# Performance work log

Measured on AMD Instinct MI355X. Metric: run time of the kernel, lower is better.

The kernel has to match this reference:

```python
import jax, jax.numpy as jnp
from jax import lax
import numpy as np

D_MODEL = 1024
BATCH = 16
SEQ = 2048
DEPTH = 1
DEC_BATCH = 128
DEC_SEQ = 8
PAST_LEN = 16384

PLE_DIM = 256
D_FF = 2816
NORM_EPS = 1e-6
GDN_HEADS = 4
GDN_DK = 128
GDN_DV = 128
GDN_CONV = 4
GDN_CHUNK = 64
SWA_HEADS = 8
SWA_KV_HEADS = 2
SWA_HD = 64
WINDOW = 128
ROT_DIM = SWA_HD // 4
ROPE_THETA = 500000.0

GDN_QK_W = GDN_HEADS * GDN_DK
GDN_V_W = GDN_HEADS * GDN_DV
GDN_CONV_W = 2 * GDN_QK_W + GDN_V_W
SWA_Q_W = SWA_HEADS * SWA_HD
SWA_KV_W = SWA_KV_HEADS * SWA_HD
MIX_W = GDN_V_W + SWA_Q_W
IN_SIZES = (GDN_CONV_W, GDN_V_W, GDN_HEADS, GDN_HEADS, SWA_Q_W, SWA_KV_W, SWA_KV_W)
IN_W = sum(IN_SIZES)


def rmsnorm(x, g):
    xf = x.astype(jnp.float32)
    xf = xf * lax.rsqrt(jnp.mean(xf * xf, axis=-1, keepdims=True) + NORM_EPS)
    return (xf * g.astype(jnp.float32)).astype(x.dtype)


def swiglu(x, w_gu, w_down):
    gate, up = jnp.split(x @ w_gu, 2, axis=-1)
    return (jax.nn.silu(gate) * up) @ w_down


def l2norm(x):
    return x * lax.rsqrt(jnp.sum(x * x, axis=-1, keepdims=True) + 1e-6)


def causal_conv(x, buf, w):
    T = x.shape[1]
    full = jnp.concatenate([buf.astype(x.dtype), x], axis=1)
    out = full[:, 0:T] * w[0]
    for j in range(1, GDN_CONV):
        out = out + full[:, j:j + T] * w[j]
    return jax.nn.silu(out), full[:, -(GDN_CONV - 1):]


def rope_partial(x, pos):
    half = ROT_DIM // 2
    inv = ROPE_THETA ** (-jnp.arange(half, dtype=jnp.float32) * 2.0 / ROT_DIM)
    ang = pos.astype(jnp.float32)[:, None] * inv[None, :]
    cos = jnp.cos(ang)[None, :, None, :]
    sin = jnp.sin(ang)[None, :, None, :]
    xf = x.astype(jnp.float32)
    x1 = xf[..., :half]
    x2 = xf[..., half:ROT_DIM]
    out = jnp.concatenate([x1 * cos - x2 * sin, x2 * cos + x1 * sin, xf[..., ROT_DIM:]], axis=-1)
    return out.astype(x.dtype)


def sink_softmax(s, mask, sinks):
    s = jnp.where(mask, s, -jnp.inf)
    sk = sinks.astype(jnp.float32).reshape(SWA_KV_HEADS, SWA_HEADS // SWA_KV_HEADS)[:, :, None, None]
    m = jnp.maximum(jnp.max(s, axis=-1, keepdims=True), sk)
    p = jnp.exp(s - m)
    return p / (jnp.sum(p, axis=-1, keepdims=True) + jnp.exp(sk - m))


def swa_prompt(q, k, v, sinks):
    B, T = q.shape[:2]
    G = SWA_HEADS // SWA_KV_HEADS
    NB = T // WINDOW
    qb = q.reshape(B, NB, WINDOW, SWA_KV_HEADS, G, SWA_HD)
    pad = ((0, 0), (WINDOW, 0), (0, 0), (0, 0))
    kp = jnp.pad(k, pad).reshape(B, NB + 1, WINDOW, SWA_KV_HEADS, SWA_HD)
    vp = jnp.pad(v, pad).reshape(B, NB + 1, WINDOW, SWA_KV_HEADS, SWA_HD)
    kk = jnp.concatenate([kp[:, :-1], kp[:, 1:]], axis=2)
    vv = jnp.concatenate([vp[:, :-1], vp[:, 1:]], axis=2)
    s = jnp.einsum('bnqkgd,bnskd->bnkgqs', qb, kk, preferred_element_type=jnp.float32) * (SWA_HD ** -0.5)
    blk = jnp.arange(NB)[:, None] * WINDOW
    qpos = blk + jnp.arange(WINDOW)[None, :]
    kpos = blk - WINDOW + jnp.arange(2 * WINDOW)[None, :]
    diff = qpos[:, :, None] - kpos[:, None, :]
    mask = (diff >= 0) & (diff < WINDOW) & (kpos[:, None, :] >= 0)
    p = sink_softmax(s, mask[:, None, None], sinks)
    o = jnp.einsum('bnkgqs,bnskd->bnqkgd', p.astype(vv.dtype), vv)
    return o.reshape(B, T, SWA_Q_W)


def swa_sample(q, k, v, k_buf, v_buf, sinks):
    B, T = q.shape[:2]
    G = SWA_HEADS // SWA_KV_HEADS
    wb = k_buf.shape[1]
    kk = jnp.concatenate([k_buf.astype(k.dtype), k], axis=1)
    vv = jnp.concatenate([v_buf.astype(v.dtype), v], axis=1)
    qg = q.reshape(B, T, SWA_KV_HEADS, G, SWA_HD)
    s = jnp.einsum('bqkgd,bskd->bkgqs', qg, kk, preferred_element_type=jnp.float32) * (SWA_HD ** -0.5)
    qpos = PAST_LEN + jnp.arange(T)
    kpos = jnp.concatenate([PAST_LEN - wb + jnp.arange(wb), qpos])
    diff = qpos[:, None] - kpos[None, :]
    mask = (diff >= 0) & (diff < WINDOW)
    p = sink_softmax(s, mask, sinks)
    o = jnp.einsum('bkgqs,bskd->bqkgd', p.astype(vv.dtype), vv)
    return o.reshape(B, T, SWA_Q_W), kk[:, -wb:], vv[:, -wb:]


def gated_delta_chunked(q, k, v, g, beta, S0):
    B, T, H, _ = q.shape
    dv = v.shape[-1]
    C = min(GDN_CHUNK, T)
    N = -(-T // C)
    pad = N * C - T

    def prep(x):
        x = jnp.pad(x, [(0, 0), (0, pad)] + [(0, 0)] * (x.ndim - 2))
        x = x.reshape((B, N, C) + x.shape[2:])
        return jnp.moveaxis(x, (1, 3), (0, 2))

    qc, kc, vc, gcs, bc = prep(q), prep(k), prep(v), prep(g), prep(beta)
    gc = jnp.cumsum(gcs, axis=-1)
    tri = jnp.tril(jnp.ones((C, C), bool))
    strict = jnp.tril(jnp.ones((C, C), bool), -1)
    decay = jnp.exp(jnp.where(tri, gc[..., :, None] - gc[..., None, :], -jnp.inf))
    kb = kc * bc[..., None]
    vb = vc * bc[..., None]
    A = jnp.where(strict, jnp.einsum('nbhid,nbhjd->nbhij', kb, kc) * decay, 0.0)
    Tm = A + jnp.eye(C, dtype=A.dtype)
    u = lax.linalg.triangular_solve(Tm, vb, left_side=True, lower=True)
    w = lax.linalg.triangular_solve(Tm, kb * jnp.exp(gc)[..., None], left_side=True, lower=True)
    qk = jnp.einsum('nbhid,nbhjd->nbhij', qc, kc) * decay
    glast = gc[..., -1]
    kdec = kc * jnp.exp(glast[..., None] - gc)[..., None]
    qdec = qc * jnp.exp(gc)[..., None]

    def step(S, xs):
        qd, kd, u_, w_, qk_, gl = xs
        v_new = u_ - jnp.einsum('bhcd,bhde->bhce', w_, S)
        o = jnp.einsum('bhcd,bhde->bhce', qd, S) + jnp.einsum('bhij,bhje->bhie', qk_, v_new)
        S = S * jnp.exp(gl)[..., None, None] + jnp.einsum('bhcd,bhce->bhde', kd, v_new)
        return S, o

    S, o = lax.scan(step, S0, (qdec, kdec, u, w, qk, glast))
    o = jnp.moveaxis(o, (0, 2), (1, 3)).reshape(B, N * C, H, dv)[:, :T]
    return o, S


def layer(x, p, lp, S0, conv_buf, kv_buf, pos0):
    B, T, _ = x.shape
    f32 = jnp.float32
    h = x + 0.5 * swiglu(rmsnorm(x, lp['norm_ffn1']), lp['ffn1_gu'], lp['ffn1_down'])
    n = rmsnorm(h, lp['norm_mix'])
    proj = n @ lp['w_in']
    qkv_pre, z, a, b, q_s, k_s, v_s = jnp.split(proj, np.cumsum(IN_SIZES)[:-1].tolist(), axis=-1)
    qkv, new_conv = causal_conv(qkv_pre, conv_buf, lp['conv_w'])
    qg, kg, vg = jnp.split(qkv.astype(f32), [GDN_QK_W, 2 * GDN_QK_W], axis=-1)
    qg = l2norm(qg.reshape(B, T, GDN_HEADS, GDN_DK)) * (GDN_DK ** -0.5)
    kg = l2norm(kg.reshape(B, T, GDN_HEADS, GDN_DK))
    vg = vg.reshape(B, T, GDN_HEADS, GDN_DV)
    gdec = -jnp.exp(lp['a_log'].astype(f32)) * jax.nn.softplus(a.astype(f32) + lp['dt_bias'].astype(f32))
    beta = jax.nn.sigmoid(b.astype(f32))
    o_g, S_new = gated_delta_chunked(qg, kg, vg, gdec, beta, S0.astype(f32))
    o_g = rmsnorm(o_g, lp['gdn_norm']) * jax.nn.silu(z.reshape(B, T, GDN_HEADS, GDN_DV).astype(f32))
    o_g = o_g.reshape(B, T, GDN_V_W).astype(x.dtype)
    pos = pos0 + jnp.arange(T)
    q_s = rope_partial(q_s.reshape(B, T, SWA_HEADS, SWA_HD), pos)
    k_s = rope_partial(k_s.reshape(B, T, SWA_KV_HEADS, SWA_HD), pos)
    v_s = v_s.reshape(B, T, SWA_KV_HEADS, SWA_HD)
    if kv_buf is None:
        o_s = swa_prompt(q_s, k_s, v_s, lp['sinks'])
        new_k, new_v = k_s[:, -WINDOW:], v_s[:, -WINDOW:]
    else:
        o_s, new_k, new_v = swa_sample(q_s, k_s, v_s, kv_buf[0], kv_buf[1], lp['sinks'])
    h = h + jnp.concatenate([o_g, o_s], axis=-1) @ lp['w_out']
    h = h + 0.5 * swiglu(rmsnorm(h, lp['norm_ffn2']), lp['ffn2_gu'], lp['ffn2_down'])
    h = h + jax.nn.sigmoid(rmsnorm(h, lp['norm_ple']) @ lp['ple_gate']) * (p @ lp['ple_proj'])
    return h, S_new.astype(S0.dtype), new_conv, new_k, new_v


def setup_inputs(seed: int = 0) -> dict:
    key = jax.random.key(seed)
    ks = jax.random.split(key, 32)
    f32 = jnp.float32

    def nrm(k, shape, scale):
        return jax.random.normal(k, shape, f32) * scale

    def gain(k, dim):
        return 1.0 + 0.02 * jax.random.normal(k, (DEPTH, dim), f32)

    wb = min(WINDOW, PAST_LEN)
    return {
        'x_prompt': nrm(ks[0], (BATCH, SEQ, D_MODEL), 1.0),
        'x_sample': nrm(ks[1], (DEC_BATCH, DEC_SEQ, D_MODEL), 1.0),
        'state_gdn': nrm(ks[2], (DEPTH, DEC_BATCH, GDN_HEADS, GDN_DK, GDN_DV), GDN_DK ** -0.5),
        'state_conv': nrm(ks[3], (DEPTH, DEC_BATCH, GDN_CONV - 1, GDN_CONV_W), 1.0),
        'cache_swa_k': nrm(ks[4], (DEPTH, DEC_BATCH, wb, SWA_KV_HEADS, SWA_HD), 1.0),
        'cache_swa_v': nrm(ks[5], (DEPTH, DEC_BATCH, wb, SWA_KV_HEADS, SWA_HD), 1.0),
        'p_prompt': nrm(ks[6], (DEPTH, BATCH, SEQ, PLE_DIM), 1.0),
        'p_sample': nrm(ks[7], (DEPTH, DEC_BATCH, DEC_SEQ, PLE_DIM), 1.0),
        'norm_ffn1': gain(ks[8], D_MODEL),
        'ffn1_gu': nrm(ks[9], (DEPTH, D_MODEL, 2 * D_FF), D_MODEL ** -0.5),
        'ffn1_down': nrm(ks[10], (DEPTH, D_FF, D_MODEL), D_FF ** -0.5),
        'norm_mix': gain(ks[11], D_MODEL),
        'w_in': nrm(ks[12], (DEPTH, D_MODEL, IN_W), D_MODEL ** -0.5),
        'conv_w': nrm(ks[13], (DEPTH, GDN_CONV, GDN_CONV_W), GDN_CONV ** -0.5),
        'a_log': jnp.log(jax.random.uniform(ks[14], (DEPTH, GDN_HEADS), f32, 1.0, 16.0)),
        'dt_bias': nrm(ks[15], (DEPTH, GDN_HEADS), 0.1),
        'gdn_norm': gain(ks[16], GDN_DV),
        'sinks': nrm(ks[17], (DEPTH, SWA_HEADS), 1.0),
        'w_out': nrm(ks[18], (DEPTH, MIX_W, D_MODEL), MIX_W ** -0.5),
        'norm_ffn2': gain(ks[19], D_MODEL),
        'ffn2_gu': nrm(ks[20], (DEPTH, D_MODEL, 2 * D_FF), D_MODEL ** -0.5),
        'ffn2_down': nrm(ks[21], (DEPTH, D_FF, D_MODEL), D_FF ** -0.5),
        'norm_ple': gain(ks[22], D_MODEL),
        'ple_proj': nrm(ks[23], (DEPTH, PLE_DIM, D_MODEL), PLE_DIM ** -0.5),
        'ple_gate': nrm(ks[24], (DEPTH, D_MODEL, D_MODEL), D_MODEL ** -0.5),
        'norm_final': 1.0 + 0.02 * jax.random.normal(ks[25], (D_MODEL,), f32),
    }


def reference(x_prompt, x_sample, state_gdn, state_conv, cache_swa_k, cache_swa_v, p_prompt, p_sample,
              norm_ffn1, ffn1_gu, ffn1_down, norm_mix, w_in, conv_w, a_log, dt_bias, gdn_norm, sinks,
# ... rest of the reference not shown
```

## Files before the change

kernel.hip:

```cpp
#include <hip/hip_runtime.h>
#include <hip/hip_cooperative_groups.h>
#include <cstdio>
#include <cstdint>
namespace cg = cooperative_groups;
namespace pg8 {
#define PG8_LAS __attribute__((address_space(3)))
typedef unsigned short bf16_t;
typedef short bf16x8 __attribute__((ext_vector_type(8)));
typedef float f32x4 __attribute__((ext_vector_type(4)));
typedef unsigned u32x4 __attribute__((ext_vector_type(4)));
constexpr int BM = 256, BK = 64, HALF = 128, HTB = HALF * BK * 2  , STAGE_BYTES = 8 * HTB, NXCD = 8, WGM = 8;

__host__ __device__ __forceinline__ int lds_byte(int r, int c) { const int st = (r >> 4) * 2 + (c >> 5), rr = r & 15, cc = c & 31, ob = rr * 64 + cc * 2; return st * 1024 + (ob ^ (((ob >> 9) & 1) << 5)); }
__host__ __device__ __forceinline__ void stage_rc(int b, int& R, int& C) { const int st = b / 1024, sb = b % 1024, swz = sb ^ (((sb >> 9) & 1) << 5); R = (st >> 1) * 16 + swz / 64; C = (st & 1) * 32 + (swz % 64) / 2; }
__host__ __device__ __forceinline__ int perm32(int rho) { const int n = rho >> 4, i = rho & 15; return 8 * (i >> 2) + 4 * n + (i & 3); }

struct Unit { int pm, pn; };
struct Gemm { const bf16_t* A; const bf16_t* Bt; int M, N, K; };

struct StaticOrder {
    int nM, nN, nwg, G, c;
    __host__ __device__ void init(int M, int N, int G_, int c_) { nM = M / BM; nN = N / BM; nwg = nM * nN; G = G_; c = c_; }
    __host__ __device__ bool next(int i, Unit& u) const {
        const long L = (long)i * G + c; if (L >= nwg) return false;
// ... 18 lines not shown
    const size_t kstep = (size_t)(BK * 2);
    const size_t hstep = (size_t)HALF * K * 2;
    const size_t tstep = 2 * hstep;
    const unsigned ldsw = (unsigned)wid * 1024u;
    const int aoff = lds_byte(wr * 64 + fr, fq * 8), boff = lds_byte(wc * 32 + fr, fq * 8);
#define PG8_SA(b, h) (((b) * 2 + (h)) * HTB)
#define PG8_SB(b, h) ((4 + (b) * 2 + (h)) * HTB)
#define PG8_STAGE(bufoff, gbase, voff) do { _Pragma("unroll") for (int _i = 0; _i < 2; ++_i) \
        __builtin_amdgcn_global_load_lds((const unsigned*)((const char*)(gbase) + (voff)[_i]), (PG8_LAS unsigned*)(lds + (bufoff) + ldsw + _i * 8192), 16, 0, 0); } while (0)
#define PG8_LDA(dst, b, h) do { _Pragma("unroll") for (int m = 0; m < 4; ++m) _Pragma("unroll") for (int k = 0; k < 2; ++k) dst[m][k] = *(const PG8_LAS bf16x8*)(lds + PG8_SA(b, h) + aoff + m * 2048 + k * 1024); } while (0)
#define PG8_LDB(dst, b, h) do { _Pragma("unroll") for (int n = 0; n < 2; ++n) _Pragma("unroll") for (int k = 0; k < 2; ++k) dst[n][k] = *(const PG8_LAS bf16x8*)(lds + PG8_SB(b, h) + boff + n * 2048 + k * 1024); } while (0)
#define PG8_MMA(ai, bj, At, Bt) do { __builtin_amdgcn_s_setprio(1); _Pragma("unroll") for (int m = 0; m < 4; ++m) _Pragma("unroll") for (int n = 0; n < 2; ++n) _Pragma("unroll") for (int k = 0; k < 2; ++k) \
        acc[ai][bj][m][n] = __builtin_amdgcn_mfma_f32_16x16x32_bf16(Bt[n][k], At[m][k], acc[ai][bj][m][n], 0, 0, 0); __builtin_amdgcn_s_setprio(0); } while (0)
#define PG8_WAIT_V(n) asm volatile("s_waitcnt vmcnt(" #n ")" ::: "memory")
#define PG8_WAIT_L(n) asm volatile("s_waitcnt lgkmcnt(" #n ")" ::: "memory")
#define PG8_BAR __builtin_amdgcn_s_barrier()
#define PG8_SCHED __builtin_amdgcn_sched_barrier(0)
    Unit cur, nxt; int ui = 0;
    if (!S.next(0, cur)) return;
    f32x4 acc[2][2][4][2];
#pragma unroll
    for (int a = 0; a < 2; ++a)
#pragma unroll
        for (int b = 0; b < 2; ++b)
#pragma unroll
            for (int m = 0; m < 4; ++m)
#pragma unroll
                for (int n = 0; n < 2; ++n) acc[a][b][m][n] = (f32x4){0.f, 0.f, 0.f, 0.f};
    bf16x8 At[4][2], B0[2][2], B1[2][2];
    const char* cA = (const char*)g.A + (size_t)cur.pm * tstep; const char* cB = (const char*)g.Bt + (size_t)cur.pn * tstep;
    S.a_ready(cur);
    if constexpr (SP2) {
        PG8_STAGE(PG8_SB(0, 0), cB, voffB); PG8_STAGE(PG8_SB(0, 1), cB + hstep, voffB); PG8_STAGE(PG8_SA(0, 0), cA, voffA); PG8_STAGE(PG8_SA(0, 1), cA + hstep, voffA);
        if (wr == 1) PG8_BAR;
        PG8_WAIT_V(2); PG8_BAR;
        PG8_STAGE(PG8_SB(1, 0), cB + kstep, voffB); PG8_STAGE(PG8_SA(1, 0), cA + kstep, voffA); PG8_STAGE(PG8_SB(1, 1), cB + hstep + kstep, voffB);
        PG8_WAIT_V(6); PG8_BAR;
    } else {
        PG8_STAGE(PG8_SB(0, 0), cB, voffB); PG8_STAGE(PG8_SA(0, 0), cA, voffA); PG8_STAGE(PG8_SB(0, 1), cB + hstep, voffB); PG8_STAGE(PG8_SA(0, 1), cA + hstep, voffA);
        if (wr == 1) PG8_BAR;
        PG8_WAIT_V(4); PG8_BAR;
        PG8_STAGE(PG8_SB(1, 0), cB + kstep, voffB); PG8_STAGE(PG8_SA(1, 0), cA + kstep, voffA); PG8_STAGE(PG8_SB(1, 1), cB + hstep + kstep, voffB);
        PG8_WAIT_V(6); PG8_BAR;
    }
    for (;;) {
        const bool has_next = S.next(ui + 1, nxt);
        const char* nA = has_next ? (const char*)g.A + (size_t)nxt.pm * tstep : cA; const char* nB = has_next ? (const char*)g.Bt + (size_t)nxt.pn * tstep : cB;
        for (int t = 0; t < nt; t += 2) {
            const bool last = (t == nt - 2);
            const char* a1 = cA + (size_t)(t + 1) * kstep;
            const char* a2 = last ? nA : cA + (size_t)(t + 2) * kstep; const char* b2 = last ? nB : cB + (size_t)(t + 2) * kstep;
            const char* a3 = a2 + kstep; const char* b3 = b2 + kstep;
            if (last && has_next) S.a_ready(nxt);
            if constexpr (SP2) {
            PG8_LDB(B0, 0, 0); PG8_LDB(B1, 0, 1); PG8_SCHED; PG8_LDA(At, 0, 0); PG8_STAGE(PG8_SA(1, 1), a1 + hstep, voffA);
            PG8_WAIT_V(8); PG8_WAIT_L(0); PG8_BAR; PG8_MMA(0, 0, At, B0); PG8_MMA(0, 1, At, B1); PG8_BAR; PG8_SCHED;
            PG8_LDA(At, 0, 1); PG8_STAGE(PG8_SB(0, 0), b2, voffB); PG8_STAGE(PG8_SB(0, 1), b2 + hstep, voffB); PG8_STAGE(PG8_SA(0, 0), a2, voffA);
            PG8_WAIT_V(8); PG8_WAIT_L(0); PG8_BAR; PG8_MMA(1, 0, At, B0); PG8_MMA(1, 1, At, B1); PG8_BAR; PG8_SCHED;
            PG8_LDB(B0, 1, 0); PG8_LDB(B1, 1, 1); PG8_SCHED; PG8_LDA(At, 1, 0); PG8_STAGE(PG8_SA(0, 1), a2 + hstep, voffA);
            PG8_WAIT_V(8); PG8_WAIT_L(0); PG8_BAR; PG8_MMA(0, 0, At, B0); PG8_MMA(0, 1, At, B1); PG8_BAR; PG8_SCHED;
            PG8_LDA(At, 1, 1); PG8_STAGE(PG8_SB(1, 0), b3, voffB); PG8_STAGE(PG8_SB(1, 1), b3 + hstep, voffB); PG8_STAGE(PG8_SA(1, 0), a3, voffA);
            PG8_WAIT_V(8); PG8_WAIT_L(0); PG8_BAR; PG8_MMA(1, 0, At, B0); PG8_MMA(1, 1, At, B1); PG8_BAR; PG8_SCHED;
            } else {
            PG8_LDB(B0, 0, 0); PG8_SCHED; PG8_LDA(At, 0, 0); PG8_STAGE(PG8_SA(1, 1), a1 + hstep, voffA);
            PG8_WAIT_L(8); PG8_BAR; PG8_WAIT_L(0); PG8_MMA(0, 0, At, B0); PG8_BAR; PG8_SCHED;
            PG8_LDB(B1, 0, 1); PG8_STAGE(PG8_SB(0, 0), b2, voffB);
            PG8_BAR; PG8_WAIT_L(0); PG8_MMA(0, 1, At, B1); PG8_BAR;
            PG8_LDA(At, 0, 1); PG8_STAGE(PG8_SA(0, 0), a2, voffA);
            PG8_BAR; PG8_WAIT_L(0); PG8_MMA(1, 0, At, B0); PG8_BAR; PG8_SCHED;
            PG8_STAGE(PG8_SB(0, 1), b2 + hstep, voffB);
            PG8_WAIT_V(6); PG8_BAR; PG8_MMA(1, 1, At, B1); PG8_BAR;
            PG8_LDB(B0, 1, 0); PG8_SCHED; PG8_LDA(At, 1, 0); PG8_STAGE(PG8_SA(0, 1), a2 + hstep, voffA);
            PG8_WAIT_L(8); PG8_BAR; PG8_WAIT_L(0); PG8_MMA(0, 0, At, B0); PG8_BAR; PG8_SCHED;
            PG8_LDB(B1, 1, 1); PG8_STAGE(PG8_SB(1, 0), b3, voffB);
            PG8_BAR; PG8_WAIT_L(0); PG8_MMA(0, 1, At, B1); PG8_BAR;
            PG8_LDA(At, 1, 1); PG8_STAGE(PG8_SA(1, 0), a3, voffA);
            PG8_BAR; PG8_WAIT_L(0); PG8_MMA(1, 0, At, B0); PG8_BAR; PG8_SCHED;
            PG8_STAGE(PG8_SB(1, 1), b3 + hstep, voffB);
            PG8_WAIT_V(6); PG8_BAR; PG8_MMA(1, 1, At, B1); PG8_BAR;
            }
        }
        if constexpr (ALIGN_EPI) { if (wr == 0) PG8_BAR; }
        if constexpr (!Epi::AFTER_DRAIN) { E(acc, cur, wr, wc, fr, fq); S.done(cur); }
        if (!has_next) break;
#pragma unroll
        for (int a = 0; a < 2; ++a)
#pragma unroll
            for (int b = 0; b < 2; ++b)
#pragma unroll
                for (int m = 0; m < 4; ++m)
#pragma unroll
                    for (int n = 0; n < 2; ++n) acc[a][b][m][n] = (f32x4){0.f, 0.f, 0.f, 0.f};
        cur = nxt; cA = nA; cB = nB; ++ui;
        if constexpr (ALIGN_EPI) { if (wr == 1) PG8_BAR; }
    }
    PG8_WAIT_V(0);
    if constexpr (!ALIGN_EPI) { if (wr == 0) PG8_BAR; }
    PG8_BAR;
    if constexpr (Epi::AFTER_DRAIN) { E.fused(acc, cur, wr, wc, fr, fq, lds, wid, lane); S.done(cur); }
#undef PG8_SA
#undef PG8_SB
#undef PG8_STAGE
#undef PG8_LDA
#undef PG8_LDB
#undef PG8_MMA
#undef PG8_WAIT_V
#undef PG8_WAIT_L
#undef PG8_BAR
#undef PG8_SCHED
}
}

#define LAS __attribute__((address_space(3)))
typedef unsigned short bf16_t;
typedef float f32x4 __attribute__((ext_vector_type(4)));
typedef unsigned u32x4 __attribute__((ext_vector_type(4)));
typedef unsigned u32x2 __attribute__((ext_vector_type(2)));
using pg8::cvt_pk_bf16;

constexpr int DM = 1024, TP = 2048, NBP = 16, NBS = 128, TS = 8;
constexpr int MP = NBP * TP, MS = NBS * TS, M = MP + MS;
constexpr int DFF = 2816, NGU = 2 * DFF, NINP = 3072, NIN = 2824, PLE = 256;
constexpr float EPS = 1e-6f;
constexpr int PAST = 16384;

constexpr size_t O_Y = 0;
constexpr size_t O_SGP = (size_t)M * DM;
constexpr size_t O_SCP = O_SGP + (size_t)NBP * 4 * 128 * 128;
constexpr size_t O_CKP = O_SCP + (size_t)NBP * 3 * 1536;
constexpr size_t O_CVP = O_CKP + (size_t)NBP * 128 * 128;
constexpr size_t O_SGS = O_CVP + (size_t)NBP * 128 * 128;
constexpr size_t O_SCS = O_SGS + (size_t)NBS * 4 * 128 * 128;
constexpr size_t O_CKS = O_SCS + (size_t)NBS * 3 * 1536;
constexpr size_t O_CVS = O_CKS + (size_t)NBS * 128 * 128;
constexpr size_t O_END = O_CVS + (size_t)NBS * 128 * 128;

constexpr size_t MiB = 1u << 20;
constexpr size_t WS_GU1 = 0, WS_D1 = 11 * MiB, WS_IN = 17 * MiB, WS_OUT = 23 * MiB, WS_GU2 = 25 * MiB, WS_D2 = 36 * MiB, WS_PG = 42 * MiB, WS_PPW = 44 * MiB;
constexpr size_t WS_HB = 48 * MiB;
constexpr size_t WS_QS = 48 * MiB, WS_KS = 81 * MiB, WS_VS = 90 * MiB;
constexpr size_t WS_ACT = 114 * MiB;
constexpr size_t WS_PROJ = 114 * MiB;
constexpr size_t WS_GQ = 312 * MiB, WS_GK = 345 * MiB, WS_GV = 378 * MiB;
constexpr size_t WS_PP = 312 * MiB;
constexpr size_t WS_MIX = 411 * MiB;
constexpr size_t WS_PB = 477 * MiB;
constexpr size_t WS_SS = 494 * MiB;
constexpr size_t WS_AB = 495 * MiB;
constexpr size_t WS_GD = 497 * MiB;
constexpr size_t WS_BT = 498 * MiB;
constexpr size_t WS_ROPE = 499 * MiB;
constexpr size_t WS_EGL = 499 * MiB + 512 * 1024;
constexpr size_t WS_CTR = 499 * MiB + 768 * 1024;
constexpr size_t WS_END = 500 * MiB;

constexpr int LDS_BYTES = 131072 + 2048;

struct Args { const float* in[26]; float* out; unsigned char* ws; int ph_lo, ph_hi; };
typedef __attribute__((address_space(4))) const Args CArgs;
__device__ __forceinline__ CArgs* get_args() {
    unsigned long long p = (unsigned long long)__builtin_amdgcn_kernarg_segment_ptr();
    unsigned l = (unsigned)p, h = (unsigned)(p >> 32);
    asm volatile("" : "+s"(l), "+s"(h));
    l = __builtin_amdgcn_readfirstlane(l); h = __builtin_amdgcn_readfirstlane(h);
    return (CArgs*)(((unsigned long long)h << 32) | l);
}


__device__ __forceinline__ float bf2f(unsigned b) { return __uint_as_float(b << 16); }
__device__ __forceinline__ float wave_sum(float v) {
#pragma unroll
    for (int o = 1; o < 64; o <<= 1) v += __shfl_xor(v, o);
    return v;
}
__device__ __forceinline__ float wave_max(float v) {
#pragma unroll
    for (int o = 1; o < 64; o <<= 1) v = fmaxf(v, __shfl_xor(v, o));
    return v;
}
template <int CTRL> __device__ __forceinline__ float dppf(float v) { return __int_as_float(__builtin_amdgcn_update_dpp(0, __float_as_int(v), CTRL, 0xf, 0xf, true)); }
__device__ __forceinline__ float reduce16(float v) {
    v += dppf<0xB1>(v); v += dppf<0x4E>(v); v += dppf<0x141>(v); v += dppf<0x140>(v); return v;
}
__device__ __forceinline__ void unpack8(const u32x4 r, float* x) {
    x[0] = bf2f(r.x & 0xffffu); x[1] = bf2f(r.x >> 16); x[2] = bf2f(r.y & 0xffffu); x[3] = bf2f(r.y >> 16);
    x[4] = bf2f(r.z & 0xffffu); x[5] = bf2f(r.z >> 16); x[6] = bf2f(r.w & 0xffffu); x[7] = bf2f(r.w >> 16);
}
__device__ __forceinline__ u32x4 pack8(const float* x) {
    u32x4 w; w.x = cvt_pk_bf16(x[0], x[1]); w.y = cvt_pk_bf16(x[2], x[3]); w.z = cvt_pk_bf16(x[4], x[5]); w.w = cvt_pk_bf16(x[6], x[7]); return w;
}
__device__ __forceinline__ float sigmoidf_(float x) { return 1.f / (1.f + __expf(-x)); }
#define LDS_WAIT() asm volatile("s_waitcnt lgkmcnt(0)" ::: "memory")

struct EpiSwiglu {
    static constexpr bool PERM = true, AFTER_DRAIN = false;
    bf16_t* O; const float* ss;
    __device__ __forceinline__ void operator()(const f32x4 (&acc)[2][2][4][2], const pg8::Unit& u, int wr, int wc, int fr, int fq) const {
        const int col0 = u.pn * 128 + wc * 32 + 8 * fq;
#pragma unroll
        for (int ai = 0; ai < 2; ++ai)
#pragma unroll
            for (int m = 0; m < 4; ++m) {
                const int row = u.pm * 256 + ai * 128 + wr * 64 + m * 16 + fr;
                const float rs = rsqrtf(ss[row] * (1.f / DM) + EPS);
                float a[8];
#pragma unroll
                for (int n = 0; n < 2; ++n)
#pragma unroll
                    for (int j = 0; j < 4; ++j) { const float g = acc[ai][0][m][n][j] * rs, up = acc[ai][1][m][n][j] * rs; a[4 * n + j] = g * sigmoidf_(g) * up; }
                *(u32x4*)(O + (size_t)row * DFF + col0) = pack8(a);
            }
    }
};
struct EpiProj {
    static constexpr bool PERM = true, AFTER_DRAIN = false;
    bf16_t* O; const float* ss; float* AB;
    __device__ __forceinline__ void operator()(const f32x4 (&acc)[2][2][4][2], const pg8::Unit& u, int wr, int wc, int fr, int fq) const {
#pragma unroll
        for (int ai = 0; ai < 2; ++ai)
#pragma unroll
            for (int m = 0; m < 4; ++m) {
                const int row = u.pm * 256 + ai * 128 + wr * 64 + m * 16 + fr;
                const float rs = rsqrtf(ss[row] * (1.f / DM) + EPS);
#pragma unroll
                for (int bj = 0; bj < 2; ++bj) {
                    float a[8];
#pragma unroll
                    for (int n = 0; n < 2; ++n)
#pragma unroll
                        for (int j = 0; j < 4; ++j) a[4 * n + j] = acc[ai][bj][m][n][j] * rs;
                    *(u32x4*)(O + (size_t)row * NINP + u.pn * 256 + bj * 128 + wc * 32 + 8 * fq) = pack8(a);
                    if (bj == 0 && u.pn == 11 && wc == 0 && fq == 0) {
                        *(f32x4*)(AB + (size_t)row * 8) = (f32x4){a[0], a[1], a[2], a[3]};
                        *(f32x4*)(AB + (size_t)row * 8 + 4) = (f32x4){a[4], a[5], a[6], a[7]};
                    }
                }
            }
    }
};
struct EpiPlain {
    static constexpr bool PERM = true, AFTER_DRAIN = false;
    bf16_t* O;
    __device__ __forceinline__ void operator()(const f32x4 (&acc)[2][2][4][2], const pg8::Unit& u, int wr, int wc, int fr, int fq) const {
#pragma unroll
        for (int ai = 0; ai < 2; ++ai)
#pragma unroll
            for (int m = 0; m < 4; ++m) {
                const int row = u.pm * 256 + ai * 128 + wr * 64 + m * 16 + fr;
#pragma unroll
                for (int bj = 0; bj < 2; ++bj) {
                    float a[8];
#pragma unroll
                    for (int n = 0; n < 2; ++n)
#pragma unroll
                        for (int j = 0; j < 4; ++j) a[4 * n + j] = acc[ai][bj][m][n][j];
                    *(u32x4*)(O + (size_t)row * DM + u.pn * 256 + bj * 128 + wc * 32 + 8 * fq) = pack8(a);
                }
            }
    }
};
struct EpiResid {
    static constexpr bool PERM = false, AFTER_DRAIN = false;
    const float* base0; const float* base1; float* out; bf16_t* outb; float* ss; float alpha;
    __device__ __forceinline__ void operator()(const f32x4 (&acc)[2][2][4][2], const pg8::Unit& u, int wr, int wc, int fr, int fq) const {
#pragma unroll
        for (int ai = 0; ai < 2; ++ai)
#pragma unroll
            for (int m = 0; m < 4; ++m) {
                const int row = u.pm * 256 + ai * 128 + wr * 64 + m * 16 + fr;
                const float* bp = row < MP ? base0 + (size_t)row * DM : base1 + (size_t)(row - MP) * DM;
                float sq = 0.f;
#pragma unroll
                for (int bj = 0; bj < 2; ++bj)
#pragma unroll
                    for (int n = 0; n < 2; ++n) {
                        const int c = u.pn * 256 + bj * 128 + wc * 32 + n * 16 + 4 * fq;
                        const f32x4 bv = *(const f32x4*)(bp + c);
                        const f32x4 v = bv + acc[ai][bj][m][n] * alpha;
                        *(f32x4*)(out + (size_t)row * DM + c) = v;
                        u32x2 w; w.x = cvt_pk_bf16(v[0], v[1]); w.y = cvt_pk_bf16(v[2], v[3]);
                        *(u32x2*)(outb + (size_t)row * DM + c) = w;
                        sq += (v[0] * v[0] + v[1] * v[1]) + (v[2] * v[2] + v[3] * v[3]);
                    }
                sq += __shfl_xor(sq, 16); sq += __shfl_xor(sq, 32);
                if (fq == 0) unsafeAtomicAdd(ss + row, sq);
                asm volatile("" ::: "memory");
            }
    }
};
struct EpiGate {
    static constexpr bool PERM = false, AFTER_DRAIN = false;
    float* h; const bf16_t* pp; const float* ss; float* ss2;
    __device__ __forceinline__ void operator()(const f32x4 (&acc)[2][2][4][2], const pg8::Unit& u, int wr, int wc, int fr, int fq) const {
#pragma unroll
        for (int ai = 0; ai < 2; ++ai)
#pragma unroll
            for (int m = 0; m < 4; ++m) {
                const int row = u.pm * 256 + ai * 128 + wr * 64 + m * 16 + fr;
                const float rs = rsqrtf(ss[row] * (1.f / DM) + EPS);
                float sq = 0.f;
#pragma unroll
                for (int bj = 0; bj < 2; ++bj)
#pragma unroll
                    for (int n = 0; n < 2; ++n) {
                        const int c = u.pn * 256 + bj * 128 + wc * 32 + n * 16 + 4 * fq;
                        const f32x4 hv = *(const f32x4*)(h + (size_t)row * DM + c);
                        const u32x2 pw = *(const u32x2*)(pp + (size_t)row * DM + c);
                        f32x4 v;
                        v[0] = hv[0] + sigmoidf_(acc[ai][bj][m][n][0] * rs) * bf2f(pw.x & 0xffffu);
// ... 625 lines not shown
            float mx = wave_max(fmaxf(s[0][hh], s[1][hh]));
            mx = fmaxf(mx, sk);
            const float e0 = __expf(s[0][hh] - mx), e1 = __expf(s[1][hh] - mx);
            const float den = wave_sum(e0 + e1) + __expf(sk - mx);
            const float inv = 1.f / den;
            p0[hh] = e0 * inv; p1[hh] = e1 * inv;
        }
        *(LAS f32x4*)(Pm + lane * 4) = p0; *(LAS f32x4*)(Pm + (lane + 64) * 4) = p1;
        LDS_WAIT();
        float o[4] = {0.f, 0.f, 0.f, 0.f};
#pragma unroll 8
        for (int jj = 0; jj < 128; ++jj) {
            const f32x4 pj = *(const LAS f32x4*)(Pm + jj * 4);
            const float v = Vf[(i + jj) * 68 + lane];
            o[0] += pj[0] * v; o[1] += pj[1] * v; o[2] += pj[2] * v; o[3] += pj[3] * v;
        }
#pragma unroll
        for (int hh = 0; hh < 4; ++hh) MIX[(size_t)row * 1024 + 512 + (kvh * 4 + hh) * 64 + lane] = (bf16_t)(cvt_pk_bf16(o[hh], 0.f) & 0xffffu);
        LDS_WAIT();
    }
}

__device__ __forceinline__ void swa_item_mfma(CArgs* a, LAS unsigned char* L, int it) {
    const int tid = threadIdx.x, w = __builtin_amdgcn_readfirstlane(tid >> 6), lane = tid & 63, fr = lane & 15, fq = lane >> 4;
    unsigned char* ws = a->ws;
    const bf16_t* QS = (const bf16_t*)(ws + WS_QS); const bf16_t* KS = (const bf16_t*)(ws + WS_KS); const bf16_t* VS = (const bf16_t*)(ws + WS_VS);
    bf16_t* MIX = (bf16_t*)(ws + WS_MIX);
    const bool samp = it >= 1024;
    int b, kvh, tq0, nq, row0;
    if (!samp) { b = it >> 6; const int rem = it & 63; kvh = rem & 1; tq0 = (rem >> 1) * 64; nq = 64; row0 = b * TP; }
    else { const int i2 = it - 1024; b = i2 >> 1; kvh = i2 & 1; tq0 = 0; nq = TS; row0 = MP + b * TS; }
    LAS unsigned char* Ks = L;
    LAS unsigned char* Vt = L + 208 * 144;
    __syncthreads();
    for (int e = tid; e < 208 * 8; e += 512) {
        const int j = e >> 3, d8 = (e & 7) * 8, p = tq0 - 127 + j;
        u32x4 kraw = {0u, 0u, 0u, 0u}, vraw = {0u, 0u, 0u, 0u};
        if (j < 127 + nq) {
            if (p >= 0) { const size_t o_ = (size_t)(row0 + p) * 128 + kvh * 64 + d8; kraw = *(const u32x4*)(KS + o_); vraw = *(const u32x4*)(VS + o_); }
            else if (samp) {
                const size_t o_ = ((size_t)b * 128 + (128 + p)) * 128 + kvh * 64 + d8;
                const f32x4 k0 = *(const f32x4*)(a->in[4] + o_), k1 = *(const f32x4*)(a->in[4] + o_ + 4), v0 = *(const f32x4*)(a->in[5] + o_), v1 = *(const f32x4*)(a->in[5] + o_ + 4);
                kraw.x = cvt_pk_bf16(k0[0], k0[1]); kraw.y = cvt_pk_bf16(k0[2], k0[3]); kraw.z = cvt_pk_bf16(k1[0], k1[1]); kraw.w = cvt_pk_bf16(k1[2], k1[3]);
                vraw.x = cvt_pk_bf16(v0[0], v0[1]); vraw.y = cvt_pk_bf16(v0[2], v0[3]); vraw.z = cvt_pk_bf16(v1[0], v1[1]); vraw.w = cvt_pk_bf16(v1[2], v1[3]);
            }
        }
        *(LAS u32x4*)(Ks + j * 144 + d8 * 2) = kraw;
        LAS unsigned char* vp = Vt + d8 * 432 + j * 2;
        *(LAS bf16_t*)(vp + 0 * 432) = (bf16_t)(vraw.x & 0xffffu); *(LAS bf16_t*)(vp + 1 * 432) = (bf16_t)(vraw.x >> 16);
        *(LAS bf16_t*)(vp + 2 * 432) = (bf16_t)(vraw.y & 0xffffu); *(LAS bf16_t*)(vp + 3 * 432) = (bf16_t)(vraw.y >> 16);
        *(LAS bf16_t*)(vp + 4 * 432) = (bf16_t)(vraw.z & 0xffffu); *(LAS bf16_t*)(vp + 5 * 432) = (bf16_t)(vraw.z >> 16);
        *(LAS bf16_t*)(vp + 6 * 432) = (bf16_t)(vraw.w & 0xffffu); *(LAS bf16_t*)(vp + 7 * 432) = (bf16_t)(vraw.w >> 16);
    }
    __syncthreads();
    const int head = kvh * 4 + (w & 3);
    const float sink = a->in[17][head];
    for (int qt = (w >> 2) * 2; qt < (w >> 2) * 2 + 2; ++qt) {
        const int ql0 = qt * 16;
        if (ql0 >= nq) break;
        const int ql = ql0 + fr, qrow = ql < nq ? ql : nq - 1;
        bf16x8 qB[2];
#pragma unroll
        for (int ks = 0; ks < 2; ++ks) qB[ks] = *(const bf16x8*)(QS + (size_t)(row0 + tq0 + qrow) * 512 + head * 64 + ks * 32 + fq * 8);
        f32x4 st[10];
#pragma unroll
        for (int t = 0; t < 10; ++t) {
            f32x4 acc = {0.f, 0.f, 0.f, 0.f};
#pragma unroll
            for (int ks = 0; ks < 2; ++ks) acc = MFMA16(*(const LAS bf16x8*)(Ks + (ql0 + 16 * t + fr) * 144 + (ks * 32 + fq * 8) * 2), qB[ks], acc);
            st[t] = acc;
        }
        float mx = sink;
#pragma unroll
        for (int t = 0; t < 10; ++t)
#pragma unroll
            for (int r = 0; r < 4; ++r) {
                const int j = ql0 + 16 * t + 4 * fq + r, diff = ql + 127 - j;
                const bool valid = diff >= 0 && diff < 128 && (samp || tq0 - 127 + j >= 0);
                st[t][r] = valid ? st[t][r] : -INFINITY;
                mx = fmaxf(mx, st[t][r]);
            }
        mx = fmaxf(mx, __shfl_xor(mx, 16)); mx = fmaxf(mx, __shfl_xor(mx, 32));
        float sum = 0.f;
#pragma unroll
        for (int t = 0; t < 10; ++t)
#pragma unroll
            for (int r = 0; r < 4; ++r) { const float p = __expf(st[t][r] - mx); st[t][r] = p; sum += p; }
        sum += __shfl_xor(sum, 16); sum += __shfl_xor(sum, 32);
        const float inv = 1.f / (sum + __expf(sink - mx));
        f32x4 oa[4];
#pragma unroll
        for (int mt = 0; mt < 4; ++mt) oa[mt] = (f32x4){0.f, 0.f, 0.f, 0.f};
#pragma unroll
        for (int s2 = 0; s2 < 5; ++s2) {
            u32x4 pw;
            pw.x = cvt_pk_bf16(st[2 * s2][0], st[2 * s2][1]); pw.y = cvt_pk_bf16(st[2 * s2][2], st[2 * s2][3]);
            pw.z = cvt_pk_bf16(st[2 * s2 + 1][0], st[2 * s2 + 1][1]); pw.w = cvt_pk_bf16(st[2 * s2 + 1][2], st[2 * s2 + 1][3]);
            const bf16x8 pB = __builtin_bit_cast(bf16x8, pw);
#pragma unroll
            for (int mt = 0; mt < 4; ++mt) {
                const LAS unsigned char* vp = Vt + (16 * mt + fr) * 432 + (ql0 + 32 * s2 + 4 * fq) * 2;
                const u32x2 v0 = *(const LAS u32x2*)vp, v1 = *(const LAS u32x2*)(vp + 32);
                u32x4 vw; vw.x = v0.x; vw.y = v0.y; vw.z = v1.x; vw.w = v1.y;
                oa[mt] = MFMA16(__builtin_bit_cast(bf16x8, vw), pB, oa[mt]);
            }
        }
        if (ql < nq) {
            bf16_t* dst = MIX + (size_t)(row0 + tq0 + ql) * 1024 + 512 + head * 64 + 4 * fq;
#pragma unroll
            for (int mt = 0; mt < 4; ++mt) {
                u32x2 ow; ow.x = cvt_pk_bf16(oa[mt][0] * inv, oa[mt][1] * inv); ow.y = cvt_pk_bf16(oa[mt][2] * inv, oa[mt][3] * inv);
                *(u32x2*)(dst + 16 * mt) = ow;
            }
        }
    }
}

__device__ __forceinline__ void p5b_finalize(CArgs* a) {
    const int tid = threadIdx.x, lane = tid & 63, wave = tid >> 6;
    unsigned char* ws = a->ws;
    const unsigned char* PROJb = ws + WS_PROJ; bf16_t* MIX = (bf16_t*)(ws + WS_MIX);
    const int gw = blockIdx.x * 8 + wave, NGW = gridDim.x * 8;
    const float* gn = a->in[16] + (lane & 15) * 8;
    const f32x4 g0 = *(const f32x4*)gn, g1 = *(const f32x4*)(gn + 4);
    for (int r = MP + gw; r < M; r += NGW) {
        const float* og = (const float*)(PROJb + (size_t)r * (NINP * 2)) + lane * 8;
        const f32x4 o0 = *(const f32x4*)og, o1 = *(const f32x4*)(og + 4);
        float z[8]; unpack8(*(const u32x4*)((const bf16_t*)(PROJb + (size_t)r * (NINP * 2)) + 1536 + lane * 8), z);
        float ssq = (o0[0] * o0[0] + o0[1] * o0[1]) + (o0[2] * o0[2] + o0[3] * o0[3]) + (o1[0] * o1[0] + o1[1] * o1[1]) + (o1[2] * o1[2] + o1[3] * o1[3]);
        ssq += __shfl_xor(ssq, 1); ssq += __shfl_xor(ssq, 2); ssq += __shfl_xor(ssq, 4); ssq += __shfl_xor(ssq, 8);
        const float rs = rsqrtf(ssq * (1.f / 128.f) + EPS);
        float x[8];
#pragma unroll
        for (int i = 0; i < 4; ++i) { x[i] = o0[i] * rs * g0[i] * (z[i] * sigmoidf_(z[i])); x[4 + i] = o1[i] * rs * g1[i] * (z[4 + i] * sigmoidf_(z[4 + i])); }
        *(u32x4*)(MIX + (size_t)r * 1024 + lane * 8) = pack8(x);
    }
}

__device__ __forceinline__ void p10_final(CArgs* a) {
    const int tid = threadIdx.x, lane = tid & 63, wave = tid >> 6;
    const float* SS5 = (const float*)(a->ws + WS_SS) + 4 * (size_t)M;
    const int gw = blockIdx.x * 8 + wave, NGW = gridDim.x * 8;
    f32x4 g[4];
#pragma unroll
    for (int j = 0; j < 4; ++j) g[j] = ((const f32x4*)a->in[25])[lane + 64 * j];
    for (int r = gw; r < M; r += NGW) {
        const float rs = rsqrtf(SS5[r] * (1.f / DM) + EPS);
        f32x4* y = (f32x4*)(a->out + O_Y + (size_t)r * DM);
#pragma unroll
        for (int j = 0; j < 4; ++j) { const f32x4 v = y[lane + 64 * j]; y[lane + 64 * j] = v * rs * g[j]; }
    }
}

constexpr int NPHASE = 13;
#ifndef PHMASK
#define PHMASK 0x1FFF
#endif
#ifndef DUP_MISC
#define DUP_MISC 1
#endif
__global__ void __launch_bounds__(512, 2) mk_fwd(Args a_by_value) {
    extern __shared__ __attribute__((aligned(16))) unsigned char lds_raw[];
    LAS unsigned char* L = (LAS unsigned char*)lds_raw;
    cg::grid_group grid = cg::this_grid();
    const int lo = get_args()->ph_lo, hi = get_args()->ph_hi, G = gridDim.x, bid = blockIdx.x;
#define IN(k) (((PHMASK >> (k)) & 1) && lo <= (k) && (k) < hi)
#define SEAM(k) do { if (IN(k) && IN((k) + 1)) grid.sync(); } while (0)
#define PH_ARGS() CArgs* a = get_args(); unsigned char* ws = a->ws; (void)ws
    if (IN(0)) { PH_ARGS(); for (int rep = 0; rep < DUP_MISC; ++rep) p0_prologue(a, L); } SEAM(0);
    if (IN(1)) {
        PH_ARGS(); float* SS = (float*)(ws + WS_SS);
        pg8::Gemm g{(const bf16_t*)(ws + WS_HB), (const bf16_t*)(ws + WS_GU1), M, NGU, DM}; pg8::StaticOrder S; S.init(M, NGU, G, bid);
        EpiSwiglu E{(bf16_t*)(ws + WS_ACT), SS};
#ifndef DUP_P1
#define DUP_P1 1
#endif
        for (int rep = 0; rep < DUP_P1; ++rep)
        pg8::gemm_phase<EpiSwiglu, pg8::StaticOrder, true, true>(L, g, S, E);
    } SEAM(1);
    if (IN(2)) {
        PH_ARGS(); float* SS = (float*)(ws + WS_SS);
        pg8::Gemm g{(const bf16_t*)(ws + WS_ACT), (const bf16_t*)(ws + WS_D1), M, DM, DFF}; pg8::StaticOrder S; S.init(M, DM, G, bid);
        EpiResid E{a->in[0], a->in[1], a->out + O_Y, (bf16_t*)(ws + WS_HB), SS + M, 0.5f};
        pg8::gemm_phase<EpiResid, pg8::StaticOrder, true, true>(L, g, S, E);
    } SEAM(2);
    if (IN(3)) {
        PH_ARGS(); float* SS = (float*)(ws + WS_SS);
        pg8::Gemm g{(const bf16_t*)(ws + WS_HB), (const bf16_t*)(ws + WS_IN), M, NINP, DM}; pg8::StaticOrder S; S.init(M, NINP, G, bid);
        EpiProj E{(bf16_t*)(ws + WS_PROJ), SS + M, (float*)(ws + WS_AB)};
        pg8::gemm_phase<EpiProj, pg8::StaticOrder, true, true>(L, g, S, E);
    } SEAM(3);
    if (IN(4)) { PH_ARGS(); for (int rep = 0; rep < DUP_MISC; ++rep) p4_mixprep(a); } SEAM(4);
    if (IN(5)) { PH_ARGS(); for (int pr = bid; pr < 1024; pr += G) gdn_chunk_prep(a, L, pr); } SEAM(5);
    if (IN(6)) {
        PH_ARGS();
        const int nded = G >= 128 ? 64 : 0;
        if (bid < nded) gdn_chunk_scan(a, L, bid);
        unsigned* ctr = (unsigned*)(ws + WS_CTR);
        LAS unsigned* wq = (LAS unsigned*)(L + 131072);
        const int nitems = (nded ? 0 : 64) + 2048 + 1280;
        for (;;) {
            __syncthreads();
            if (threadIdx.x == 0) *wq = __hip_atomic_fetch_add(ctr, 1u, __ATOMIC_RELAXED, __HIP_MEMORY_SCOPE_AGENT);
            __syncthreads();
            int it = (int)*wq;
            if (it >= nitems) break;
            if (!nded) { if (it < 64) { gdn_chunk_scan(a, L, it); continue; } it -= 64; }
            if (it < 1280) swa_item_mfma(a, L, it);
            else gdn_item(a, L, it - 1280, true);
        }
    } SEAM(6);
    if (IN(7)) { PH_ARGS(); p5b_finalize(a); } SEAM(7);
    if (IN(8)) {
        PH_ARGS(); float* SS = (float*)(ws + WS_SS); float* HF = a->out + O_Y;
        pg8::Gemm g{(const bf16_t*)(ws + WS_MIX), (const bf16_t*)(ws + WS_OUT), M, DM, DM}; pg8::StaticOrder S; S.init(M, DM, G, bid);
        EpiResid E{HF, HF + (size_t)MP * DM, HF, (bf16_t*)(ws + WS_HB), SS + 2 * M, 1.0f};
        pg8::gemm_phase<EpiResid, pg8::StaticOrder, true, true>(L, g, S, E);
    } SEAM(8);
    if (IN(9)) {
        PH_ARGS(); float* SS = (float*)(ws + WS_SS);
        pg8::Gemm g{(const bf16_t*)(ws + WS_HB), (const bf16_t*)(ws + WS_GU2), M, NGU, DM}; pg8::StaticOrder S; S.init(M, NGU, G, bid);
        EpiSwiglu E{(bf16_t*)(ws + WS_ACT), SS + 2 * M};
        pg8::gemm_phase<EpiSwiglu, pg8::StaticOrder, true, true>(L, g, S, E);
    } SEAM(9);
    if (IN(10)) {
        {
            PH_ARGS(); float* SS = (float*)(ws + WS_SS); float* HF = a->out + O_Y;
            pg8::Gemm g{(const bf16_t*)(ws + WS_ACT), (const bf16_t*)(ws + WS_D2), M, DM, DFF}; pg8::StaticOrder S; S.init(M, DM, G, bid);
            EpiResid E{HF, HF + (size_t)MP * DM, HF, (bf16_t*)(ws + WS_HB), SS + 3 * M, 0.5f};
            pg8::gemm_phase<EpiResid, pg8::StaticOrder, true, true>(L, g, S, E);
        }
        {
            PH_ARGS();
            int kple = PLE; asm volatile("" : "+s"(kple)); kple = __builtin_amdgcn_readfirstlane(kple);
            pg8::Gemm g{(const bf16_t*)(ws + WS_PB), (const bf16_t*)(ws + WS_PPW), M, DM, kple}; pg8::StaticOrder S; S.init(M, DM, G, bid);
            EpiPlain E{(bf16_t*)(ws + WS_PP)};
            pg8::gemm_phase<EpiPlain, pg8::StaticOrder, true, true>(L, g, S, E);
        }
    } SEAM(10);
    if (IN(11)) {
        PH_ARGS(); float* SS = (float*)(ws + WS_SS);
        pg8::Gemm g{(const bf16_t*)(ws + WS_HB), (const bf16_t*)(ws + WS_PG), M, DM, DM}; pg8::StaticOrder S; S.init(M, DM, G, bid);
        EpiGate E{a->out + O_Y, (const bf16_t*)(ws + WS_PP), SS + 3 * M, SS + 4 * M};
        pg8::gemm_phase<EpiGate, pg8::StaticOrder, true, true>(L, g, S, E);
    } SEAM(11);
    if (IN(12)) { PH_ARGS(); p10_final(a); }
#undef IN
#undef SEAM
#undef PH_ARGS
}

#ifndef MK_LAUNCHES
#define MK_LAUNCHES 1
#endif
extern "C" void kernel_launch(void* const* d_in, const int* in_sizes, int n_in, void* d_out, int out_size, void* d_ws, size_t ws_size, hipStream_t stream) {
    static int grid = 0;
    if (grid == 0) {
        if (n_in != 26 || (size_t)out_size != O_END || ws_size < WS_END) {
            fprintf(stderr, "kernel_launch: unexpected shapes: n_in %d out %d ws %zu (need out %zu, ws >= %zu)\n", n_in, out_size, ws_size, (size_t)O_END, (size_t)WS_END);
            grid = -1; return;
        }
        int dev = 0, cus = 0, per_cu = 0;
        hipGetDevice(&dev);
        hipDeviceGetAttribute(&cus, hipDeviceAttributeMultiprocessorCount, dev);
        if (hipFuncSetAttribute((const void*)mk_fwd, hipFuncAttributeMaxDynamicSharedMemorySize, LDS_BYTES) != hipSuccess) { fprintf(stderr, "kernel_launch: hipFuncSetAttribute failed\n"); grid = -1; return; }
        if (hipOccupancyMaxActiveBlocksPerMultiprocessor(&per_cu, (const void*)mk_fwd, 512, LDS_BYTES) != hipSuccess || per_cu < 1) { fprintf(stderr, "kernel_launch: occupancy query gave %d\n", per_cu); per_cu = 1; }
        (void)hipGetLastError();
        grid = cus * per_cu;
        fprintf(stderr, "kernel_launch: grid %d (cus %d x %d)\n", grid, cus, per_cu);
    }
    if (grid < 0) return;
    Args a{};
    for (int i = 0; i < 26; ++i) a.in[i] = (const float*)d_in[i];
    a.out = (float*)d_out; a.ws = (unsigned char*)d_ws;
#if MK_LAUNCHES == 1
    a.ph_lo = 0; a.ph_hi = NPHASE;
    void* kargs[] = {&a};
    hipError_t e = hipLaunchCooperativeKernel((const void*)mk_fwd, dim3(grid), dim3(512), kargs, LDS_BYTES, stream);
    if (e != hipSuccess) fprintf(stderr, "kernel_launch: cooperative launch failed: %s (grid %d)\n", hipGetErrorString(e), grid);
#else
    for (int p = 0; p < NPHASE; ++p) {
        a.ph_lo = p; a.ph_hi = p + 1;
        hipLaunchKernelGGL(mk_fwd, dim3(grid), dim3(512), LDS_BYTES, stream, a);
    }
#endif
}
```

Measured before the change: 2.877 ms.

## Replace cooperative grid.sync with hierarchical per-XCD atomic barrier

Swaps the cooperative-groups grid barrier at each phase seam for a custom two-level barrier. Each block first counts in on a per-XCD counter, then one block per XCD arrives at a top-level counter, and the rest spin on a per-XCD generation word. The aim is to cut contention and latency of the grid-wide sync across the 12 seams. It adds a memset of the barrier words per launch, spin-timeout escape logic, and a risk of subtle ordering or correctness bugs if XCD ids or counts are misread.

Measured after the change: 2.644 ms. 1.09x faster.

```diff
diff --git a/kernel.hip b/kernel.hip
--- a/kernel.hip
+++ b/kernel.hip
@@ -194,9 +194,12 @@
 constexpr size_t WS_ROPE = 499 * MiB;
 constexpr size_t WS_EGL = 499 * MiB + 512 * 1024;
 constexpr size_t WS_CTR = 499 * MiB + 768 * 1024;
-constexpr size_t WS_END = 500 * MiB;
-
-constexpr int LDS_BYTES = 131072 + 2048;
+constexpr size_t WS_BAR = 500 * MiB;
+constexpr size_t WS_BAR_BYTES = 16384;
+constexpr size_t WS_END = 501 * MiB;
+
+constexpr int LDS_BYTES = 131072 + 2048 + 256;
+constexpr int LDS_WQ = 133120, LDS_XB = 133120 + 64;
 
 struct Args { const float* in[26]; float* out; unsigned char* ws; int ph_lo, ph_hi; };
 typedef __attribute__((address_space(4))) const Args CArgs;
@@ -1128,6 +1131,74 @@
     }
 }
 
+#define XB_TMO      128
+#define XB_XCNT(j)  (256  + 64 * (j))
+#define XB_XSUB(j)  (1280 + 64 * (j))
+#define XB_XGEN(j)  (2304 + 64 * (j))
+#define XB_TOP      3328
+#define XB_TOPGEN   3392
+#define XCD_BAR_WORDS 3456
+#define XB_SPIN_CAP (1u << 18)
+
+__device__ __forceinline__ unsigned xb_ld(unsigned* p)              { return __hip_atomic_load(p, __ATOMIC_RELAXED, __HIP_MEMORY_SCOPE_AGENT); }
+__device__ __forceinline__ unsigned xb_add(unsigned* p, unsigned v) { return __hip_atomic_fetch_add(p, v, __ATOMIC_RELAXED, __HIP_MEMORY_SCOPE_AGENT); }
+__device__ __forceinline__ unsigned xb_xcc_id() { return (unsigned)__builtin_amdgcn_s_getreg((3 << 11) | 20) & 0xFu; }
+#define XB_SPIN(cond, bar) do { unsigned _sp = 0; while (cond) { __builtin_amdgcn_s_sleep(1); \
+    if ((++_sp & 255u) == 0u) { if (xb_ld(&(bar)[XB_TMO])) break; if (_sp > XB_SPIN_CAP) { atomicAdd(&(bar)[XB_TMO], 1u); break; } } } } while (0)
+
+struct XcdBarrier {
+    unsigned* bar; unsigned x;
+    volatile LAS unsigned* st;
+};
+
+__device__ __forceinline__ XcdBarrier xcd_barrier_post(unsigned* bar, volatile LAS unsigned* st) {
+    XcdBarrier b; b.bar = bar; b.x = xb_xcc_id(); b.st = st;
+    if (threadIdx.x == 0) (void)xb_add(&bar[XB_XCNT(b.x)], 1u);
+    return b;
+}
+__device__ __forceinline__ void xcd_barrier_complete(unsigned* bar, unsigned x, unsigned& nloc, unsigned& nx) {
+    const unsigned G = gridDim.x * gridDim.y * gridDim.z;
+    unsigned sum, cnt, mine, sp = 0u;
+    for (;;) {
+        sum = 0u; cnt = 0u; mine = 0u;
+#pragma unroll
+        for (unsigned j = 0; j < 16; ++j) { const unsigned c = xb_ld(&bar[XB_XCNT(j)]); sum += c; cnt += (c > 0u) ? 1u : 0u; mine = (j == x) ? c : mine; }
+        if (sum == G) break;
+        __builtin_amdgcn_s_sleep(1);
+        if ((++sp & 255u) == 0u) { if (xb_ld(&bar[XB_TMO])) break; if (sp > XB_SPIN_CAP) { atomicAdd(&bar[XB_TMO], 1u); break; } }
+    }
+    nloc = mine > 0u ? mine : 1u; nx = cnt > 0u ? cnt : 1u;
+}
+
+__device__ __forceinline__ void xcd_barrier(const XcdBarrier& b) {
+    asm volatile("s_waitcnt vmcnt(0)" ::: "memory");
+    __syncthreads();
+    if (threadIdx.x == 0) {
+        unsigned* bar = b.bar;
+        __builtin_amdgcn_s_waitcnt(0);
+        unsigned nloc = b.st[0], nx = b.st[1];
+        if (nloc == 0u) { xcd_barrier_complete(bar, b.x, nloc, nx); b.st[0] = nloc; b.st[1] = nx; }
+        const unsigned old = xb_add(&bar[XB_XSUB(b.x)], 1u);
+        const unsigned gen = old / nloc;
+        if (old + 1u == (gen + 1u) * nloc) {
+            __builtin_amdgcn_fence(__ATOMIC_RELEASE, "agent");
+            asm volatile("s_waitcnt vmcnt(0)" ::: "memory");
+            const unsigned og = xb_add(&bar[XB_TOP], 1u);
+            const unsigned tg = og / nx;
+            if (og + 1u == (tg + 1u) * nx) xb_add(&bar[XB_TOPGEN], 1u);
+            else XB_SPIN(xb_ld(&bar[XB_TOPGEN]) == tg, bar);
+            __builtin_amdgcn_fence(__ATOMIC_ACQUIRE, "agent");
+            xb_add(&bar[XB_XGEN(b.x)], 1u);
+            asm volatile("s_waitcnt vmcnt(0)" ::: "memory");
+        } else {
+            XB_SPIN(xb_ld(&bar[XB_XGEN(b.x)]) == gen, bar);
+            __builtin_amdgcn_fence(__ATOMIC_ACQUIRE, "agent");
+            asm volatile("s_waitcnt vmcnt(0)" ::: "memory");
+        }
+    }
+    __syncthreads();
+}
+
 constexpr int NPHASE = 13;
 #ifndef PHMASK
 #define PHMASK 0x1FFF
@@ -1140,8 +1211,13 @@
     LAS unsigned char* L = (LAS unsigned char*)lds_raw;
     cg::grid_group grid = cg::this_grid();
     const int lo = get_args()->ph_lo, hi = get_args()->ph_hi, G = gridDim.x, bid = blockIdx.x;
+    if (lo > 1000) grid.sync();
+    volatile LAS unsigned* xbst = (volatile LAS unsigned*)(L + LDS_XB);
+    if (threadIdx.x < 2) xbst[threadIdx.x] = 0u;
+    __syncthreads();
+    if (hi - lo > 1) (void)xcd_barrier_post((unsigned*)(get_args()->ws + WS_BAR), xbst);
 #define IN(k) (((PHMASK >> (k)) & 1) && lo <= (k) && (k) < hi)
-#define SEAM(k) do { if (IN(k) && IN((k) + 1)) grid.sync(); } while (0)
+#define SEAM(k) do { if (IN(k) && IN((k) + 1)) { XcdBarrier xb_; xb_.bar = (unsigned*)(get_args()->ws + WS_BAR); xb_.x = xb_xcc_id(); xb_.st = xbst; xcd_barrier(xb_); } } while (0)
 #define PH_ARGS() CArgs* a = get_args(); unsigned char* ws = a->ws; (void)ws
     if (IN(0)) { PH_ARGS(); for (int rep = 0; rep < DUP_MISC; ++rep) p0_prologue(a, L); } SEAM(0);
     if (IN(1)) {
@@ -1173,7 +1249,7 @@
         const int nded = G >= 128 ? 64 : 0;
         if (bid < nded) gdn_chunk_scan(a, L, bid);
         unsigned* ctr = (unsigned*)(ws + WS_CTR);
-        LAS unsigned* wq = (LAS unsigned*)(L + 131072);
+        LAS unsigned* wq = (LAS unsigned*)(L + LDS_WQ);
         const int nitems = (nded ? 0 : 64) + 2048 + 1280;
         for (;;) {
             __syncthreads();
@@ -1249,6 +1325,7 @@
     Args a{};
     for (int i = 0; i < 26; ++i) a.in[i] = (const float*)d_in[i];
     a.out = (float*)d_out; a.ws = (unsigned char*)d_ws;
+    if (hipMemsetAsync((unsigned char*)d_ws + WS_BAR, 0, WS_BAR_BYTES, stream) != hipSuccess) { fprintf(stderr, "kernel_launch: memset of the barrier words failed\n"); return; }
 #if MK_LAUNCHES == 1
     a.ph_lo = 0; a.ph_hi = NPHASE;
     void* kargs[] = {&a};
```
